# Performance work log

Measured on AMD Instinct MI355X. Metric: run time of the kernel, lower is better.

The kernel has to match this reference:

```python
import math
import jax
import jax.numpy as jnp
from jax import lax
import numpy as np

D_MODEL = 1024
BATCH = 16
SEQ = 4096
DEPTH = 4

CHUNK = 64
BLOCK_Q = 128
N_BRANCH = 4
HEAD_DIM = 64
BRANCH_HEADS = 4
BRANCH_WIDTH = BRANCH_HEADS * HEAD_DIM

LRU_WIDTH = BRANCH_WIDTH
LRU_BLOCKS = BRANCH_HEADS
LRU_BLOCK = LRU_WIDTH // LRU_BLOCKS
LRU_C = 8.0
CONV_W = 4
SB_HEADS = BRANCH_HEADS
SB_WIDTH = BRANCH_WIDTH
GDN_HEADS = BRANCH_HEADS
GDN_WIDTH = BRANCH_WIDTH
RW_HEADS = BRANCH_HEADS
RW_WIDTH = BRANCH_WIDTH
W_LORA = 32
A_LORA = 32
G_LORA = 64
RW_LN_EPS = 64e-5
FFN_DIM = 2816
FFN_CONV_W = 3
EPS = 1e-6

LRU_IN = (LRU_WIDTH, LRU_WIDTH)
SB_IN = (SB_WIDTH, SB_WIDTH, SB_WIDTH)
GDN_IN = (GDN_WIDTH, GDN_WIDTH, GDN_WIDTH, GDN_WIDTH, GDN_HEADS, GDN_HEADS)
RW_IN = (RW_WIDTH, RW_WIDTH, RW_WIDTH, W_LORA, A_LORA, G_LORA)
MIXER_IN = (sum(LRU_IN), sum(SB_IN), sum(GDN_IN), sum(RW_IN))
IN_DIM = sum(MIXER_IN)


def _split(t, widths):
    cuts = [int(v) for v in np.cumsum(widths)[:-1]]
    return jnp.split(t, cuts, axis=-1)


def rms_norm(x, g):
    xf = x.astype(jnp.float32)
    y = xf * lax.rsqrt(jnp.mean(xf * xf, axis=-1, keepdims=True) + EPS)
    return (y * g.astype(jnp.float32)).astype(x.dtype)


def l2_normalize(t):
    return t * lax.rsqrt(jnp.sum(t * t, axis=-1, keepdims=True) + EPS)


def causal_depthwise_conv(x, w):
    width, seq = w.shape[0], x.shape[1]
    xp = jnp.pad(x, ((0, 0), (width - 1, 0), (0, 0)))
    return sum(xp[:, j:j + seq] * w[j] for j in range(width))


def token_shift(x):
    return jnp.pad(x, ((0, 0), (1, 0), (0, 0)))[:, :-1]


def rg_lru_branch(p, conv_w, conv_b, w_r, b_r, w_i, b_i, lam):
    bsz, seq, _ = p.shape
    x_in, y_in = _split(p, LRU_IN)
    u = (causal_depthwise_conv(x_in, conv_w) + conv_b).astype(jnp.float32)
    ub = u.reshape(bsz, seq, LRU_BLOCKS, LRU_BLOCK)
    r = jax.nn.sigmoid(jnp.einsum('bsne,nef->bsnf', ub, w_r.astype(jnp.float32)).reshape(bsz, seq, LRU_WIDTH) + b_r)
    i = jax.nn.sigmoid(jnp.einsum('bsne,nef->bsnf', ub, w_i.astype(jnp.float32)).reshape(bsz, seq, LRU_WIDTH) + b_i)
    log_a = -LRU_C * r * jax.nn.softplus(-lam.astype(jnp.float32))
    a = jnp.exp(log_a)
    b = jnp.sqrt(-jnp.expm1(2.0 * log_a)) * (i * u)

    def combine(e1, e2):
        return (e1[0] * e2[0], e2[0] * e1[1] + e2[1])

    _, h = lax.associative_scan(combine, (a, b), axis=1)
    return (h * jax.nn.gelu(y_in.astype(jnp.float32))).astype(p.dtype)


def stick_breaking_branch(p):
    bsz, seq, _ = p.shape
    q, k, v = [t.reshape(bsz, seq, SB_HEADS, HEAD_DIM).astype(jnp.float32) for t in _split(p, SB_IN)]
    scale = HEAD_DIM ** -0.5
    blocks = []
    for blk in range(seq // BLOCK_Q):
        start, end = blk * BLOCK_Q, (blk + 1) * BLOCK_Q
        z = jnp.einsum('bqhd,bshd->bhqs', q[:, start:end], k[:, :end]) * scale
        t_pos = start + jnp.arange(BLOCK_Q)
        s_pos = jnp.arange(end)
        past = s_pos[None, :] < t_pos[:, None]
        neg_log_keep = jnp.where(past, jax.nn.softplus(z), 0.0)
        between = lax.cumsum(neg_log_keep, axis=3, reverse=True) - neg_log_keep
        weight = jnp.where(past, jnp.exp(jax.nn.log_sigmoid(z) - between), 0.0)
        blocks.append(jnp.einsum('bhqs,bshd->bqhd', weight, v[:, :end]))
    return jnp.concatenate(blocks, axis=1).reshape(bsz, seq, SB_WIDTH).astype(p.dtype)


def chunked_gated_delta_rule(q, k, v, g, beta):
    bsz, seq, nh, dk = q.shape
    dv = v.shape[-1]
    nc = seq // CHUNK

    def chunks(t):
        return t.reshape(bsz, nc, CHUNK, nh, t.shape[-1]).transpose(0, 3, 1, 2, 4)

    q, k, v = chunks(q), chunks(k), chunks(v)
    g = g.reshape(bsz, nc, CHUNK, nh).transpose(0, 3, 1, 2)
    beta = beta.reshape(bsz, nc, CHUNK, nh).transpose(0, 3, 1, 2)
    G = jnp.cumsum(g, axis=-1)
    pos = jnp.arange(CHUNK)
    incl = pos[:, None] >= pos[None, :]
    strict = pos[:, None] > pos[None, :]
    decay = jnp.exp(jnp.where(incl, G[..., :, None] - G[..., None, :], -jnp.inf))
    k_beta = k * beta[..., None]
    lower = jnp.where(strict, jnp.einsum('bhnid,bhnjd->bhnij', k_beta, k) * decay, 0.0)
    rhs = jnp.concatenate([v * beta[..., None], k_beta * jnp.exp(G)[..., None]], axis=-1)
    sol = lax.linalg.triangular_solve(lower + jnp.eye(CHUNK, dtype=lower.dtype), rhs,
                                      left_side=True, lower=True, unit_diagonal=True)
    u_intra, w_state = sol[..., :dv], sol[..., dv:]
    qk = jnp.einsum('bhnid,bhnjd->bhnij', q, k) * decay
    q_dec = q * jnp.exp(G)[..., None]
    G_last = G[..., -1:]
    k_dec = k * jnp.exp(G_last - G)[..., None]
    chunk_decay = jnp.exp(G_last[..., 0])

    def step(state, inp):
        u_i, w_i, qk_i, qd_i, kd_i, cd_i = inp
        u = u_i - jnp.einsum('bhik,bhkv->bhiv', w_i, state)
        o = jnp.einsum('bhik,bhkv->bhiv', qd_i, state) + jnp.einsum('bhij,bhjv->bhiv', qk_i, u)
        state = state * cd_i[..., None, None] + jnp.einsum('bhjk,bhjv->bhkv', kd_i, u)
        return state, o

    xs = tuple(jnp.moveaxis(t, 2, 0) for t in (u_intra, w_state, qk, q_dec, k_dec, chunk_decay))
    _, o = lax.scan(step, jnp.zeros((bsz, nh, dk, dv), q.dtype), xs)
    return o.transpose(1, 0, 3, 2, 4).reshape(bsz, seq, nh, dv)


def gated_deltanet_branch(p, conv_w, a_log, dt_bias, norm_g):
    bsz, seq, _ = p.shape
    q, k, v, z, a_in, b_in = _split(p, GDN_IN)
    qkv = jax.nn.silu(causal_depthwise_conv(jnp.concatenate([q, k, v], axis=-1), conv_w)).astype(jnp.float32)

    def heads(t):
        return t.reshape(bsz, seq, GDN_HEADS, HEAD_DIM)

    q, k, v = [heads(t) for t in jnp.split(qkv, 3, axis=-1)]
    q = l2_normalize(q) * (HEAD_DIM ** -0.5)
    k = l2_normalize(k)
    beta = jax.nn.sigmoid(b_in.astype(jnp.float32))
    g = -jnp.exp(a_log.astype(jnp.float32)) * jax.nn.softplus(a_in.astype(jnp.float32) + dt_bias.astype(jnp.float32))
    o = chunked_gated_delta_rule(q, k, v, g, beta)
    o = o * lax.rsqrt(jnp.mean(o * o, axis=-1, keepdims=True) + EPS) * norm_g.astype(jnp.float32)
    o = o * jax.nn.silu(heads(z.astype(jnp.float32)))
    return o.reshape(bsz, seq, GDN_WIDTH).astype(p.dtype)


def rwkv7_scan(r, w, k, v, kk, a):
    bsz, _, nh, hd = r.shape

    def step(state, inp):
        r_t, w_t, k_t, v_t, kk_t, a_t = inp
        sa = jnp.einsum('bhvk,bhk->bhv', state, -kk_t)
        state = (state * w_t[:, :, None, :] + sa[..., None] * (kk_t * a_t)[:, :, None, :]
                 + v_t[..., None] * k_t[:, :, None, :])
        return state, jnp.einsum('bhvk,bhk->bhv', state, r_t)

    xs = tuple(jnp.moveaxis(t, 1, 0) for t in (r, w, k, v, kk, a))
    _, y = lax.scan(step, jnp.zeros((bsz, nh, hd, hd), r.dtype), xs)
    return jnp.moveaxis(y, 0, 1)


def rwkv7_branch(p, mu, w0, w_up, a0, a_up, g_up, k_k, k_a, r_k, ln_g, ln_b):
    bsz, seq, _ = p.shape
    pf = p.astype(jnp.float32)
    pf = pf + (token_shift(pf) - pf) * mu
    r, k, v, xw, xa, xg = _split(pf, RW_IN)
    w_log = -jax.nn.softplus(-(w0 + jnp.tanh(xw) @ w_up)) - 0.5
    decay = jnp.exp(-jnp.exp(w_log))
    a = jax.nn.sigmoid(a0 + xa @ a_up)
    gate = jax.nn.sigmoid(xg) @ g_up

    def heads(t):
        return t.reshape(bsz, seq, RW_HEADS, HEAD_DIM)

    kk = l2_normalize(heads(k * k_k))
    k = k * (1.0 + (a - 1.0) * k_a)
    r_h, k_h, v_h = heads(r), heads(k), heads(v)
    y = rwkv7_scan(r_h, heads(decay), k_h, v_h, kk, heads(a))
    mean = jnp.mean(y, axis=-1, keepdims=True)
    var = jnp.mean(jnp.square(y - mean), axis=-1, keepdims=True)
    y = ((y - mean) * lax.rsqrt(var + RW_LN_EPS)).reshape(bsz, seq, RW_WIDTH) * ln_g + ln_b
    bonus = jnp.sum(r_h * k_h * r_k, axis=-1, keepdims=True) * v_h
    return ((y + bonus.reshape(bsz, seq, RW_WIDTH)) * gate).astype(p.dtype)


def conv_ffn(h, w_gate, w_up, conv_w, w_down):
    a = causal_depthwise_conv(h @ w_gate, conv_w)
    return (jax.nn.gelu(a) * (h @ w_up)) @ w_down


def setup_inputs(seed: int = 0) -> dict:
    key = jax.random.key(seed)
    keys = iter(jax.random.split(key, 64))
    f32 = jnp.float32
    L, D = DEPTH, D_MODEL

    def nrm(shape, scale):
        return jax.random.normal(next(keys), shape, f32) * scale

    def uni(shape, lo, hi):
        return jax.random.uniform(next(keys), shape, f32, lo, hi)

    x = nrm((BATCH, SEQ, D), 1.0)
    c = nrm((BATCH, D), 1.0)
    s = uni((L, LRU_WIDTH), 0.9, 0.999) ** (1.0 / LRU_C)
    lru_lambda = jnp.log(s) - jnp.log1p(-s)
    dt = jnp.exp(uni((L, GDN_HEADS), math.log(1e-3), math.log(1e-1)))
    gdn_dt_bias = dt + jnp.log(-jnp.expm1(-dt))
    return {
        'x': x,
        'c': c,
        'norm1_g': 1.0 + nrm((L, D), 0.02),
        'norm2_g': 1.0 + nrm((L, D), 0.02),
        'final_g': 1.0 + nrm((D,), 0.02),
        'w_ada': nrm((L, D, 6 * D), D ** -0.5),
        'b_ada': nrm((L, 6 * D), 0.02),
        'w_in': nrm((L, D, IN_DIM), D ** -0.5),
        'lru_conv_w': nrm((L, CONV_W, LRU_WIDTH), CONV_W ** -0.5),
        'lru_conv_b': nrm((L, LRU_WIDTH), 0.02),
        'lru_w_r': nrm((L, LRU_BLOCKS, LRU_BLOCK, LRU_BLOCK), LRU_BLOCK ** -0.5),
        'lru_b_r': nrm((L, LRU_WIDTH), 0.02),
        'lru_w_i': nrm((L, LRU_BLOCKS, LRU_BLOCK, LRU_BLOCK), LRU_BLOCK ** -0.5),
        'lru_b_i': nrm((L, LRU_WIDTH), 0.02),
        'lru_lambda': lru_lambda,
        'gdn_conv_w': nrm((L, CONV_W, 3 * GDN_WIDTH), CONV_W ** -0.5),
        'gdn_a_log': jnp.log(uni((L, GDN_HEADS), 1.0, 16.0)),
        'gdn_dt_bias': gdn_dt_bias,
        'gdn_norm_g': 1.0 + nrm((L, HEAD_DIM), 0.02),
        'rw_mu': uni((L, sum(RW_IN)), 0.0, 1.0),
        'rw_w0': uni((L, RW_WIDTH), -6.0, -1.0),
        'rw_w_up': nrm((L, W_LORA, RW_WIDTH), W_LORA ** -0.5),
        'rw_a0': nrm((L, RW_WIDTH), 0.1),
        'rw_a_up': nrm((L, A_LORA, RW_WIDTH), A_LORA ** -0.5),
        'rw_g_up': nrm((L, G_LORA, RW_WIDTH), G_LORA ** -0.5),
        'rw_k_k': 0.85 + nrm((L, RW_WIDTH), 0.05),
        'rw_k_a': 1.0 + nrm((L, RW_WIDTH), 0.05),
        'rw_r_k': nrm((L, RW_HEADS, HEAD_DIM), 0.1),
# ... rest of the reference not shown
```

## Files before the change

kernel.hip:

```cpp
#include <hip/hip_runtime.h>
#include <hip/hip_cooperative_groups.h>
#include <cstdio>
namespace cg = cooperative_groups;

typedef unsigned short bf16_t;
typedef short bf16x8 __attribute__((ext_vector_type(8)));
typedef short s16x4 __attribute__((ext_vector_type(4)));
typedef float f32x4 __attribute__((ext_vector_type(4)));
typedef float f32x16 __attribute__((ext_vector_type(16)));
typedef unsigned u32x4 __attribute__((ext_vector_type(4)));
#define DI __device__ __forceinline__

constexpr int NTOK = 65536, DM = 1024, SEQ = 4096, PSTR = 3328, FFN = 2816, AUS = 5632;
constexpr int C_LRU_X = 0, C_LRU_Y = 256, C_SB_Q = 512, C_SB_K = 768, C_SB_V = 1024;
constexpr int C_GDN_Q = 1280, C_GDN_Z = 2048, C_GDN_A = 2304, C_GDN_B = 2308, C_RW = 2312;
constexpr float EPSF = 1e-6f;
#ifndef MASK
#define MASK 0x1ffff
#endif
#ifndef REP_M1
#define REP_M1 1
#endif
#ifndef REP_M2
#define REP_M2 1
// ... 348 lines not shown
struct EpiResid {
  static constexpr bool PERM = false;
  const float* xold; float* xnew; const float* modp; const float* bada; int l, gate_idx;
  DI void operator()(const f32x4 (&acc)[2][2][4][2], const Unit& u, int wr, int wc, int fr, int fq) const {
    const int row0 = u.pm * BM + wr * 64 + fr, col0 = u.pn * BM + wc * 32 + 4 * fq;
    const int b = (u.pm * BM) / SEQ;
    f32x4 gv[2][2];
#pragma unroll
    for (int bj = 0; bj < 2; ++bj)
#pragma unroll
      for (int n = 0; n < 2; ++n)
#pragma unroll
        for (int j = 0; j < 4; ++j) gv[bj][n][j] = modv(modp, bada, l, b, gate_idx + col0 + bj * HALF + n * 16 + j);
#pragma unroll
    for (int ai = 0; ai < 2; ++ai)
#pragma unroll
      for (int m = 0; m < 4; ++m) { const size_t ro = (size_t)(row0 + ai * HALF + m * 16) * DM + col0;
#pragma unroll
        for (int bj = 0; bj < 2; ++bj)
#pragma unroll
          for (int n = 0; n < 2; ++n) {
            const f32x4 xo = *(const f32x4*)(xold + ro + bj * HALF + n * 16);
            *(f32x4*)(xnew + ro + bj * HALF + n * 16) = xo + gv[bj][n] * acc[ai][bj][m][n];
          } }
  }
};
struct EpiFfnAct {
  static constexpr bool PERM = true;
  bf16_t* ACT; const bf16_t* APRE; const float* cw;
  DI void operator()(const f32x4 (&acc)[2][2][4][2], const Unit& u, int wr, int wc, int fr, int fq) const {
    const int row0 = u.pm * BM + wr * 64 + fr, col0 = u.pn * BM + wc * 32 + 8 * fq;
#pragma unroll
    for (int ai = 0; ai < 2; ++ai)
#pragma unroll
      for (int m = 0; m < 4; ++m) {
        asm volatile("" ::: "memory");
        const int row = row0 + ai * HALF + m * 16; const int sp = row & (SEQ - 1);
        const bf16_t* ap = APRE + (size_t)row * FFN + col0;
        bf16_t* op = ACT + (size_t)row * FFN + col0;
#pragma unroll
        for (int bj = 0; bj < 2; ++bj) {
          const int c = bj * HALF;
          const bf16x8 z8 = {0, 0, 0, 0, 0, 0, 0, 0};
          const bf16x8 a0 = *(const bf16x8*)(ap + c);
          const bf16x8 a1 = sp >= 1 ? *(const bf16x8*)(ap - FFN + c) : z8;
          const bf16x8 a2 = sp >= 2 ? *(const bf16x8*)(ap - 2 * FFN + c) : z8;
          float o[8];
#pragma unroll
          for (int hh = 0; hh < 2; ++hh) {
            const f32x4 w0 = *(const f32x4*)(cw + col0 + c + 4 * hh), w1 = *(const f32x4*)(cw + FFN + col0 + c + 4 * hh), w2 = *(const f32x4*)(cw + 2 * FFN + col0 + c + 4 * hh);
#pragma unroll
            for (int j = 0; j < 4; ++j) {
              const float cv = w0[j] * bf2f((bf16_t)a2[4 * hh + j]) + w1[j] * bf2f((bf16_t)a1[4 * hh + j]) + w2[j] * bf2f((bf16_t)a0[4 * hh + j]);
              o[4 * hh + j] = geluf_(cv) * acc[ai][bj][m][hh][j];
            }
          }
          u32x4 w; w.x = cvt_pk_bf16(o[0], o[1]); w.y = cvt_pk_bf16(o[2], o[3]); w.z = cvt_pk_bf16(o[4], o[5]); w.w = cvt_pk_bf16(o[6], o[7]);
          *(u32x4*)(op + c) = w;
        }
      }
  }
};
struct EpiGateMix {
  static constexpr bool PERM = true;
  bf16_t* MIX; float* MIX32; const bf16_t* BH; const float* bias;
  DI void operator()(const f32x4 (&acc)[2][2][4][2], const Unit& u, int wr, int wc, int fr, int fq) const {
    const int row0 = u.pm * BM + wr * 64 + fr, col0 = u.pn * BM + wc * 32 + 8 * fq;
    const bool rmw = u.aux > 0, fin = u.aux == 3;
    f32x4 bv[2][2];
#pragma unroll
    for (int bj = 0; bj < 2; ++bj)
#pragma unroll
      for (int n = 0; n < 2; ++n) bv[bj][n] = *(const f32x4*)(bias + u.aux * 1024 + col0 + bj * HALF + 4 * n);
    const f32x4 z4 = {0.f, 0.f, 0.f, 0.f};
    bf16x8 nb[2]; f32x4 nm[2][2];
#define GM_LOAD(it_) { const size_t row_ = (size_t)(row0 + ((it_) >> 2) * HALF + ((it_) & 3) * 16); \
      _Pragma("unroll") for (int bj = 0; bj < 2; ++bj) { nb[bj] = *(const bf16x8*)(BH + row_ * 4096 + u.aux * 1024 + col0 + bj * HALF); \
        nm[bj][0] = rmw ? *(const f32x4*)(MIX32 + row_ * DM + col0 + bj * HALF) : z4; nm[bj][1] = rmw ? *(const f32x4*)(MIX32 + row_ * DM + col0 + bj * HALF + 4) : z4; } }
    GM_LOAD(0);
#pragma unroll
    for (int it = 0; it < 8; ++it) {
      const int ai = it >> 2, m = it & 3;
      bf16x8 cb[2]; f32x4 cm[2][2];
#pragma unroll
      for (int bj = 0; bj < 2; ++bj) { cb[bj] = nb[bj]; cm[bj][0] = nm[bj][0]; cm[bj][1] = nm[bj][1]; }
      if (it + 1 < 8) GM_LOAD(it + 1);
      const size_t ro = (size_t)(row0 + ai * HALF + m * 16) * DM + col0;
#pragma unroll
      for (int bj = 0; bj < 2; ++bj) {
        f32x4 o[2];
#pragma unroll
        for (int hh = 0; hh < 2; ++hh)
#pragma unroll
          for (int j = 0; j < 4; ++j)
            o[hh][j] = sigmoidf_(acc[ai][bj][m][hh][j] + bv[bj][hh][j]) * bf2f((bf16_t)cb[bj][4 * hh + j]) + cm[bj][hh][j];
        if (fin) {
          u32x4 w; w.x = cvt_pk_bf16(o[0][0], o[0][1]); w.y = cvt_pk_bf16(o[0][2], o[0][3]); w.z = cvt_pk_bf16(o[1][0], o[1][1]); w.w = cvt_pk_bf16(o[1][2], o[1][3]);
          *(u32x4*)(MIX + ro + bj * HALF) = w;
        } else {
          *(f32x4*)(MIX32 + ro + bj * HALF) = o[0]; *(f32x4*)(MIX32 + ro + bj * HALF + 4) = o[1];
        }
      }
    }
#undef GM_LOAD
  }
};
}

DI void phase_ffn_act(const Params& p, int l) {
  bf16_t* AU = (bf16_t*)(p.ws + OFF_P);
  const float* cw = p.in[I_FCW] + (size_t)l * 3 * FFN;
  const int nthr = gridDim.x * NTHR;
  for (int run = obid() * NTHR + otid(); run < 1024 * 352; run += nthr) {
    const int ch = run / 352, j8 = run % 352, j0 = j8 * 8;
    float w0[8], w1[8], w2[8];
#pragma unroll
    for (int e = 0; e < 8; ++e) { w0[e] = cw[j0 + e]; w1[e] = cw[FFN + j0 + e]; w2[e] = cw[2 * FFN + j0 + e]; }
    const int t0 = ch * 64, s0 = t0 % SEQ;
    float a1[8], a2[8];
#pragma unroll
    for (int e = 0; e < 8; ++e) { a1[e] = 0.f; a2[e] = 0.f; }
    if (s0 > 0) {
      bf16x8 v1 = *(const bf16x8*)(AU + (size_t)(t0 - 1) * AUS + j0);
      bf16x8 v2 = *(const bf16x8*)(AU + (size_t)(t0 - 2) * AUS + j0);
#pragma unroll
      for (int e = 0; e < 8; ++e) { a1[e] = bf2f((bf16_t)v1[e]); a2[e] = bf2f((bf16_t)v2[e]); }
    }
    for (int t = t0; t < t0 + 64; ++t) {
      bf16x8 va = *(const bf16x8*)(AU + (size_t)t * AUS + j0);
      bf16x8 vu = *(const bf16x8*)(AU + (size_t)t * AUS + FFN + j0);
      float o[8];
#pragma unroll
      for (int e = 0; e < 8; ++e) {
        float a0 = bf2f((bf16_t)va[e]);
        float cv = w0[e] * a2[e] + w1[e] * a1[e] + w2[e] * a0;
        o[e] = geluf_(cv) * bf2f((bf16_t)vu[e]);
        a2[e] = a1[e]; a1[e] = a0;
      }
      uint4 ov = {pack2(o[0], o[1]), pack2(o[2], o[3]), pack2(o[4], o[5]), pack2(o[6], o[7])};
      *(uint4*)(AU + (size_t)t * AUS + FFN + j0) = ov;
    }
  }
}

DI float mixf(bf16_t cur, bf16_t prev, float mu) { const float c = bf2f(cur); return c + (bf2f(prev) - c) * mu; }
DI void rw_prep_item(const Params& p, int l, int item, char* smem) {
  const bf16_t* P = (const bf16_t*)(p.ws + OFF_P);
  bf16_t* RD = (bf16_t*)(p.ws + OFF_L);
  bf16_t* RKK = (bf16_t*)(p.ws + OFF_L + GSZ);
  bf16_t* RA = (bf16_t*)(p.ws + OFF_L + 2 * GSZ);
  bf16_t* RG = (bf16_t*)(p.ws + OFF_L + 3 * GSZ);
  float* BON = (float*)(p.ws + OFF_BON);
  const int b = item >> 6, ct = item & 63;
  const int tid = otid(), lane = tid & 63, wv = tid >> 6, hd = wv & 3, tp = wv >> 2;
  float* st = (float*)smem + wv * 128;
  const int hc = hd * 64 + lane;
  const float* mu = p.in[I_RMU] + (size_t)l * 896;
  float wup[32], aup[32], gup[64];
  {
    const float* wp = p.in[I_RWUP] + (size_t)l * 32 * 256 + hc;
    const float* ap = p.in[I_RAUP] + (size_t)l * 32 * 256 + hc;
    const float* gp = p.in[I_RGUP] + (size_t)l * 64 * 256 + hc;
    asm volatile("" : "+v"(wp), "+v"(ap), "+v"(gp));
#pragma unroll
    for (int j = 0; j < 32; ++j) { wup[j] = wp[j * 256]; aup[j] = ap[j * 256]; }
#pragma unroll
    for (int j = 0; j < 64; ++j) gup[j] = gp[j * 256];
  }
  const float w0c = p.in[I_RW0][l * 256 + hc], a0c = p.in[I_RA0][l * 256 + hc], kkc = p.in[I_RKK][l * 256 + hc],
              kac = p.in[I_RKA][l * 256 + hc], rkc = p.in[I_RRK][l * 256 + hc];
  const float mu_r = mu[hc], mu_k = mu[256 + hc], mu_1 = mu[768 + lane], mu_2 = mu[832 + lane];
  const size_t tok0 = (size_t)b * SEQ + ct * 64 + tp;
  bf16_t nx[8];
#define RWLOAD(i_)                                                                         \
  {                                                                                        \
    const bf16_t* pr_ = P + (tok0 + 2 * (i_)) * PSTR + C_RW;                               \
    nx[0] = pr_[hc]; nx[1] = pr_[256 + hc]; nx[2] = pr_[768 + lane]; nx[3] = pr_[832 + lane]; \
    if (ct * 64 + tp + 2 * (i_) > 0) {                                                     \
      const bf16_t* pp_ = pr_ - PSTR;                                                      \
      nx[4] = pp_[hc]; nx[5] = pp_[256 + hc]; nx[6] = pp_[768 + lane]; nx[7] = pp_[832 + lane]; \
    } else { nx[4] = 0; nx[5] = 0; nx[6] = 0; nx[7] = 0; }                                 \
  }
  RWLOAD(0);
#pragma unroll 1
  for (int i = 0; i < 32; ++i) {
    bf16_t cu[8];
#pragma unroll
    for (int e = 0; e < 8; ++e) cu[e] = nx[e];
    if (i + 1 < 32) RWLOAD(i + 1);
    const float r = mixf(cu[0], cu[4], mu_r), k = mixf(cu[1], cu[5], mu_k), m1 = mixf(cu[2], cu[6], mu_1), m2 = mixf(cu[3], cu[7], mu_2);
    __builtin_amdgcn_wave_barrier();
    st[lane] = lane < 32 ? tanhf_(m1) : m1;
    st[64 + lane] = sigmoidf_(m2);
    __builtin_amdgcn_wave_barrier();
    float wl = w0c, al = a0c, gt = 0.f;
#pragma unroll
    for (int j4 = 0; j4 < 8; ++j4) {
      const f32x4 tx = *(const f32x4*)(st + 4 * j4), xa = *(const f32x4*)(st + 32 + 4 * j4);
#pragma unroll
      for (int e = 0; e < 4; ++e) { wl += tx[e] * wup[4 * j4 + e]; al += xa[e] * aup[4 * j4 + e]; }
    }
#pragma unroll
    for (int j4 = 0; j4 < 16; ++j4) {
      const f32x4 sg = *(const f32x4*)(st + 64 + 4 * j4);
#pragma unroll
      for (int e = 0; e < 4; ++e) gt += sg[e] * gup[4 * j4 + e];
    }
    const float wlog = -softplusf_(-wl) - 0.5f;
    const float ee = __expf(wlog);
    const float dd = 1.f - __expf(-ee);
    const float a = sigmoidf_(al);
    const float kkr = k * kkc;
    const float kp = k * (1.f + (a - 1.f) * kac);
    const float ss = wave_sum(kkr * kkr);
    const float kk = kkr * rsqrtf(ss + EPSF);
    const float bn = wave_sum(r * kp * rkc);
    const size_t tok = tok0 + 2 * i;
    RD[tok * 256 + hc] = f2bf(dd); RKK[tok * 256 + hc] = f2bf(kk); RA[tok * 256 + hc] = f2bf(a); RG[tok * 256 + hc] = f2bf(gt);
    if (lane == 0) BON[tok * 4 + hd] = bn;
  }
#undef RWLOAD
}

DI void rwkv_scan_item(const Params& p, int l, int b, int hd, int half, char* smem) {
  const bf16_t* P = (const bf16_t*)(p.ws + OFF_P);
  bf16_t* O = (bf16_t*)(p.ws + OFF_O);
  const bf16_t* RD = (const bf16_t*)(p.ws + OFF_L);
  const bf16_t* RKK = (const bf16_t*)(p.ws + OFF_L + GSZ);
  const bf16_t* RA = (const bf16_t*)(p.ws + OFF_L + 2 * GSZ);
  float* fb = (float*)smem;
  float* Yb = fb + 2 * 6208;
  const int tid = otid(), lane = tid & 63, wv = tid >> 6;
  const int hc = hd * 64 + lane;
  constexpr int NCH = SEQ / 16;
  float S[8];
#pragma unroll
  for (int j = 0; j < 8; ++j) S[j] = 0.f;
  const int rl = lane >> 3, kq = lane & 7, vloc = (wv & 3) * 8 + rl, vrow = half * 32 + vloc;
  const float* mu = p.in[I_RMU] + (size_t)l * 896;
  const float mu_r = mu[hc], mu_k = mu[256 + hc], mu_v = mu[512 + hc];
  const float kac = p.in[I_RKA][l * 256 + hc];
  const int pw = wv & 3;
  unsigned raw[4][9];
#pragma unroll
  for (int j = 0; j < 4; ++j)
#pragma unroll
    for (int e = 0; e < 9; ++e) raw[j][e] = 0u;
#define RAWLOAD(i_)                                                                                 \
  {                                                                                                 \
    _Pragma("unroll") for (int j = 0; j < 4; ++j) {                                                 \
      const int s_ = (i_) * 16 + pw * 4 + j;                                                        \
      const size_t tok_ = (size_t)b * SEQ + s_;                                                     \
      const bf16_t* pr_ = P + tok_ * PSTR + C_RW;                                                   \
      raw[j][0] = pr_[hc]; raw[j][1] = pr_[256 + hc]; raw[j][2] = pr_[512 + hc];                    \
      if (s_ > 0) { raw[j][3] = (pr_ - PSTR)[hc]; raw[j][4] = (pr_ - PSTR)[256 + hc]; raw[j][5] = (pr_ - PSTR)[512 + hc]; } \
      else { raw[j][3] = 0u; raw[j][4] = 0u; raw[j][5] = 0u; }                                      \
      raw[j][6] = RD[tok_ * 256 + hc]; raw[j][7] = RKK[tok_ * 256 + hc]; raw[j][8] = RA[tok_ * 256 + hc]; \
    }                                                                                               \
  }
#define RBAR() { asm volatile("s_waitcnt lgkmcnt(0)" ::: "memory"); __builtin_amdgcn_s_barrier(); asm volatile("" ::: "memory"); }
  if (wv >= 4) RAWLOAD(0);
#pragma unroll 1
  for (int i = 0; i < NCH + 2; ++i) {
    if (wv >= 4) {
      float* B = fb + (i & 1) * 6208;
      if (i >= 2) {
        const float* Yc = Yb + (i & 1) * 512;
        if (lane < 32) {
#pragma unroll
          for (int j = 0; j < 4; ++j) {
            const int tl = pw * 4 + j;
            const size_t tok = (size_t)b * SEQ + (i - 2) * 16 + tl;
            O[tok * DM + 768 + hd * 64 + half * 32 + lane] = f2bf(Yc[tl * 32 + lane]);
          }
        }
      }
      if (i < NCH) {
#pragma unroll
        for (int j = 0; j < 4; ++j) {
          const int tl = pw * 4 + j;
          const float r = mixf((bf16_t)raw[j][0], (bf16_t)raw[j][3], mu_r), k = mixf((bf16_t)raw[j][1], (bf16_t)raw[j][4], mu_k), v = mixf((bf16_t)raw[j][2], (bf16_t)raw[j][5], mu_v);
          const float w = 1.f - bf2f((bf16_t)raw[j][6]), kk = bf2f((bf16_t)raw[j][7]), a = bf2f((bf16_t)raw[j][8]);
          const float ka = kk * a, kp = k * (1.f + (a - 1.f) * kac);
          const float c1 = wave_sum(ka * r), c2 = wave_sum(kp * r);
          B[tl * 64 + lane] = w; B[1024 + tl * 64 + lane] = kk; B[2048 + tl * 64 + lane] = ka; B[3072 + tl * 64 + lane] = kp;
          B[4096 + tl * 64 + lane] = w * r; B[5120 + tl * 64 + lane] = v;
          if (lane == 0) { B[6144 + tl * 2] = c1; B[6144 + tl * 2 + 1] = c2; }
        }
        if (i + 1 < NCH) RAWLOAD(i + 1);
      }
    } else if (i >= 1 && i <= NCH) {
      const float* B = fb + ((i - 1) & 1) * 6208;
      float* Yc = Yb + ((i - 1) & 1) * 512;
      f32x4 vw[2][10]; float vvv[2]; float2 vsc[2];
#define RWLD(t_, s_)                                                                              \
      { const float* bt_ = B + (t_) * 64 + kq * 8;                                                 \
        _Pragma("unroll") for (int q_ = 0; q_ < 5; ++q_) { vw[s_][2 * q_] = *(const f32x4*)(bt_ + 1024 * q_); vw[s_][2 * q_ + 1] = *(const f32x4*)(bt_ + 1024 * q_ + 4); } \
        vvv[s_] = B[5120 + (t_) * 64 + vrow]; vsc[s_] = *(const float2*)(B + 6144 + (t_) * 2); }
      RWLD(0, 0);
#pragma unroll
      for (int t = 0; t < 16; ++t) {
        const int cs = t & 1;
        if (t + 1 < 16) RWLD(t + 1, cs ^ 1);
        const f32x4 w0 = vw[cs][0], w1 = vw[cs][1], kk0 = vw[cs][2], kk1 = vw[cs][3], ka0 = vw[cs][4], ka1 = vw[cs][5],
                    kp0 = vw[cs][6], kp1 = vw[cs][7], wr0 = vw[cs][8], wr1 = vw[cs][9];
        const float vv = vvv[cs]; const float2 sc = vsc[cs];
        float d0 = 0.f, e0 = 0.f;
#pragma unroll
        for (int j = 0; j < 4; ++j) { d0 += S[j] * kk0[j] + S[j + 4] * kk1[j]; e0 += S[j] * wr0[j] + S[j + 4] * wr1[j]; }
        d0 = reduce8(d0); e0 = reduce8(e0);
        const float sa0 = -d0;
        const float y0 = e0 + sa0 * sc.x + vv * sc.y;
#pragma unroll
        for (int j = 0; j < 4; ++j) {
          S[j] = S[j] * w0[j] + sa0 * ka0[j] + vv * kp0[j]; S[j + 4] = S[j + 4] * w1[j] + sa0 * ka1[j] + vv * kp1[j];
        }
        if (kq == 0) Yc[t * 32 + vloc] = y0;
      }
#undef RWLD
    }
    RBAR();
  }
#undef RAWLOAD
#undef RBAR
}

DI void rwkv_post(const Params& p, int l) {
  const bf16_t* P = (const bf16_t*)(p.ws + OFF_P);
  bf16_t* O = (bf16_t*)(p.ws + OFF_O);
  const bf16_t* RG = (const bf16_t*)(p.ws + OFF_L + 3 * GSZ);
  const float* BON = (const float*)(p.ws + OFF_BON);
  const int tid = otid(), lane = tid & 63, wv = tid >> 6;
  const float* mu = p.in[I_RMU] + (size_t)l * 896;
  const int nw = gridDim.x * 8;
  for (int task0 = (obid() * 8 + wv) * 4; task0 < NTOK * 4; task0 += nw * 4) {
    float yv[4], vv[4], gv[4], bv[4];
#pragma unroll
    for (int q = 0; q < 4; ++q) {
      const int task = task0 + q; const size_t tok = task >> 2; const int hd = task & 3, hc = hd * 64 + lane;
      yv[q] = bf2f(O[tok * DM + 768 + hc]);
      const bf16_t cur = P[tok * PSTR + C_RW + 512 + hc];
      const bf16_t prev = (tok % SEQ) ? P[(tok - 1) * PSTR + C_RW + 512 + hc] : (bf16_t)0;
      vv[q] = mixf(cur, prev, mu[512 + hc]);
      gv[q] = bf2f(RG[tok * 256 + hc]); bv[q] = BON[tok * 4 + hd];
    }
#pragma unroll
    for (int q = 0; q < 4; ++q) {
      const int task = task0 + q; const size_t tok = task >> 2; const int hd = task & 3, hc = hd * 64 + lane;
      const float mean = wave_sum(yv[q]) * (1.f / 64.f);
      const float d = yv[q] - mean;
      const float var = wave_sum(d * d) * (1.f / 64.f);
      const float yn = d * rsqrtf(var + 64e-5f) * p.in[I_RLG][l * 256 + hc] + p.in[I_RLB][l * 256 + hc];
      O[tok * DM + 768 + hc] = f2bf((yn + bv[q] * vv[q]) * gv[q]);
    }
  }
}

DI void sb_item(const Params& p, int item, char* smem) {
  const bf16_t* P = (const bf16_t*)(p.ws + OFF_P);
  bf16_t* O = (bf16_t*)(p.ws + OFF_O);
  const int qt = item & 15, hd = (item >> 4) & 3, b = item >> 6;
  const int tid = otid(), lane = tid & 63, wv = tid >> 6, r = lane & 31, h = lane >> 5;
  bf16_t* Vt = (bf16_t*)(smem + wv * 8704);
  const int q0 = qt * 256 + wv * 32;
  const int sq = q0 + r;
  const size_t tokb = (size_t)b * SEQ;
  bf16x8 qf[4];
#pragma unroll
  for (int ks = 0; ks < 4; ++ks) qf[ks] = *(const bf16x8*)(P + (tokb + sq) * PSTR + C_SB_Q + hd * 64 + ks * 16 + h * 8);
  f32x16 accO[2];
#pragma unroll
  for (int i = 0; i < 16; ++i) { accO[0][i] = 0.f; accO[1][i] = 0.f; }
  float Prun = 1.f;
  bf16x8 kf[2][4];
// ... 390 lines not shown
#pragma unroll
      for (int e = 0; e < 8; ++e) { hh = av[e] * hh + hv[e]; A *= av[e]; }
    }
    for (; k < ct; ++k) { const float a_ = ca[(size_t)k * 256], h_ = chp[(size_t)k * 256]; hh = a_ * hh + h_; A *= a_; }
    XC[(sc * 256 + c) * 2] = A; XC[(sc * 256 + c) * 2 + 1] = hh;
  }
  __syncthreads();
  if (mode == 1) {
    const float h0 = XC[c * 2 + 1], A1 = XC[(256 + c) * 2], h1 = XC[(256 + c) * 2 + 1];
    carry = A1 * h0 + h1;
    if (sc == 1) carry = CA[((size_t)b * 128 + 2 * ct) * 256 + c] * carry + CH[((size_t)b * 128 + 2 * ct) * 256 + c];
  }
  {
    const float cb = p.in[I_LCB][l * 256 + c];
    const float c0 = p.in[I_LCW][(l * 4 + 0) * 256 + c], c1 = p.in[I_LCW][(l * 4 + 1) * 256 + c],
                c2 = p.in[I_LCW][(l * 4 + 2) * 256 + c], c3 = p.in[I_LCW][(l * 4 + 3) * 256 + c];
    for (int t = sc * 32; t < sc * 32 + 32; ++t)
      U[t * 256 + c] = cb + c0 * bf2f(XS[t * 256 + c]) + c1 * bf2f(XS[(t + 1) * 256 + c]) + c2 * bf2f(XS[(t + 2) * 256 + c]) + c3 * bf2f(XS[(t + 3) * 256 + c]);
  }
  __syncthreads();
  {
    const int n = c >> 6, f = c & 63;
    float wr[64], wi[64];
    {
      const float* wrp = p.in[I_LWR] + (((size_t)l * 4 + n) * 64) * 64 + f;
      const float* wip = p.in[I_LWI] + (((size_t)l * 4 + n) * 64) * 64 + f;
      asm volatile("" : "+v"(wrp), "+v"(wip));
#pragma unroll
      for (int e = 0; e < 64; ++e) { wr[e] = wrp[e * 64]; wi[e] = wip[e * 64]; }
    }
    const float br = p.in[I_LBR][l * 256 + c], bi = p.in[I_LBI][l * 256 + c];
    const float lamsp = softplusf_(-p.in[I_LLAM][l * 256 + c]);
    float hl = carry, ac = 1.f;
    for (int t = sc * 32; t < sc * 32 + 32; ++t) {
      float ar = br, ai = bi;
#pragma unroll
      for (int e4 = 0; e4 < 16; ++e4) {
        const f32x4 uu = *(const f32x4*)(U + t * 256 + n * 64 + e4 * 4);
#pragma unroll
        for (int e = 0; e < 4; ++e) { ar += uu[e] * wr[e4 * 4 + e]; ai += uu[e] * wi[e4 * 4 + e]; }
      }
      const float rg = sigmoidf_(ar), ig = sigmoidf_(ai);
      const float la = -8.f * rg * lamsp;
      const float a = __expf(la);
      const float bb = sqrtf(fmaxf(0.f, 1.f - __expf(2.f * la))) * (ig * U[t * 256 + c]);
      hl = a * hl + bb; ac *= a;
      if (mode == 1) {
        const size_t tok = (size_t)b * SEQ + ct * 64 + t;
        const float y = bf2f(P[tok * PSTR + C_LRU_Y + c]);
        O[tok * DM + c] = f2bf(hl * geluf_(y));
      }
    }
    if (mode == 0) {
      const int ck = ct * 2 + sc;
      CA[((size_t)b * 128 + ck) * 256 + c] = ac; CH[((size_t)b * 128 + ck) * 256 + c] = hl;
    }
  }
}


#define XB_TMO      128
#define XB_XCNT(j)  (256  + 64 * (j))
#define XB_XSUB(j)  (1280 + 64 * (j))
#define XB_XGEN(j)  (2304 + 64 * (j))
#define XB_TOP      3328
#define XB_TOPGEN   3392
#define XCD_BAR_WORDS 3456
#define XB_SPIN_CAP (1u << 18)
#define XLAS __attribute__((address_space(3)))
DI unsigned xb_ld(unsigned* p)              { return __hip_atomic_load(p, __ATOMIC_RELAXED, __HIP_MEMORY_SCOPE_AGENT); }
DI unsigned xb_add(unsigned* p, unsigned v) { return __hip_atomic_fetch_add(p, v, __ATOMIC_RELAXED, __HIP_MEMORY_SCOPE_AGENT); }
DI unsigned xb_xcc_id() { return (unsigned)__builtin_amdgcn_s_getreg((3 << 11) | 20) & 0xFu; }
#define XB_SPIN(cond, bar) do { unsigned _sp = 0; while (cond) { __builtin_amdgcn_s_sleep(1); \
    if ((++_sp & 255u) == 0u) { if (xb_ld(&(bar)[XB_TMO])) break; if (_sp > XB_SPIN_CAP) { atomicAdd(&(bar)[XB_TMO], 1u); break; } } } } while (0)
struct XcdBarrier { unsigned* bar; unsigned x; volatile XLAS unsigned* st; };
DI XcdBarrier xcd_barrier_post(unsigned* bar, volatile XLAS unsigned* st) {
  XcdBarrier b; b.bar = bar; b.x = xb_xcc_id(); b.st = st;
  if (threadIdx.x == 0) (void)xb_add(&bar[XB_XCNT(b.x)], 1u);
  return b;
}
DI void xcd_barrier_complete(unsigned* bar, unsigned x, unsigned& nloc, unsigned& nx) {
  const unsigned G = gridDim.x * gridDim.y * gridDim.z;
  unsigned sum, cnt, mine, sp = 0u;
  for (;;) {
    sum = 0u; cnt = 0u; mine = 0u;
#pragma unroll
    for (unsigned j = 0; j < 16; ++j) { const unsigned c = xb_ld(&bar[XB_XCNT(j)]); sum += c; cnt += (c > 0u) ? 1u : 0u; mine = (j == x) ? c : mine; }
    if (sum == G) break;
    __builtin_amdgcn_s_sleep(1);
    if ((++sp & 255u) == 0u) { if (xb_ld(&bar[XB_TMO])) break; if (sp > XB_SPIN_CAP) { atomicAdd(&bar[XB_TMO], 1u); break; } }
  }
  nloc = mine > 0u ? mine : 1u; nx = cnt > 0u ? cnt : 1u;
}
DI void xcd_barrier(const XcdBarrier& b) {
  asm volatile("s_waitcnt vmcnt(0)" ::: "memory");
  __syncthreads();
  if (threadIdx.x == 0) {
    unsigned* bar = b.bar;
    __builtin_amdgcn_s_waitcnt(0);
    unsigned nloc = b.st[0], nx = b.st[1];
    if (nloc == 0u) { xcd_barrier_complete(bar, b.x, nloc, nx); b.st[0] = nloc; b.st[1] = nx; }
    const unsigned old = xb_add(&bar[XB_XSUB(b.x)], 1u);
    const unsigned gen = old / nloc;
    if (old + 1u == (gen + 1u) * nloc) {
      __builtin_amdgcn_fence(__ATOMIC_RELEASE, "agent");
      asm volatile("s_waitcnt vmcnt(0)" ::: "memory");
      const unsigned og = xb_add(&bar[XB_TOP], 1u);
      const unsigned tg = og / nx;
      if (og + 1u == (tg + 1u) * nx) xb_add(&bar[XB_TOPGEN], 1u);
      else XB_SPIN(xb_ld(&bar[XB_TOPGEN]) == tg, bar);
      __builtin_amdgcn_fence(__ATOMIC_ACQUIRE, "agent");
      xb_add(&bar[XB_XGEN(b.x)], 1u);
      asm volatile("s_waitcnt vmcnt(0)" ::: "memory");
    } else {
      XB_SPIN(xb_ld(&bar[XB_XGEN(b.x)]) == gen, bar);
      __builtin_amdgcn_fence(__ATOMIC_ACQUIRE, "agent");
      asm volatile("s_waitcnt vmcnt(0)" ::: "memory");
    }
  }
  __syncthreads();
}

__global__ void __launch_bounds__(NTHR) mega(Params p) {
  extern __shared__ __attribute__((aligned(16))) char smem[];
  cg::grid_group grid = cg::this_grid();
  const int tid = threadIdx.x;
  bf16_t* H = (bf16_t*)(p.ws + OFF_H);
  bf16_t* PB = (bf16_t*)(p.ws + OFF_P);
  PG_LAS unsigned char* lds = (PG_LAS unsigned char*)smem;
  volatile XLAS unsigned* xst = (volatile XLAS unsigned*)(smem + 131072);
  if (tid < 2) xst[tid] = 0u;
  __syncthreads();
  const XcdBarrier xb = xcd_barrier_post((unsigned*)(p.ws + OFF_BAR), xst);

  for (int rep = 0; rep < REP_MISC; ++rep) {
  if (MASK & 1) phase_mod(p, smem);
  grid.sync();
  }
  for (int l = 0; l < 4; ++l) {
    const float* xcur = (l == 0) ? p.in[I_X] : p.out;
    for (int rep = 0; rep < REP_MISC; ++rep) {
    if (MASK & 2) phase_convert(p, l, smem);
    if (MASK & 4) phase_norm(p, xcur, p.in[I_N1G] + l * 1024, l, 1024, 0, H, nullptr);
    xcd_barrier(xb);
    }
    for (int rep = 0; rep < REP_G; ++rep) {
    if (MASK & 8) { pg::Order<1> S; S.init(NTOK, PSTR, gridDim.x, blockIdx.x); pg::EpiBf16<0> E{PB, PSTR, nullptr};
      pg::gemm_phase(lds, H, DM, (const bf16_t*)(p.ws + OFF_WIN), 1024, S, E); }
    xcd_barrier(xb);
    }
    for (int rep = 0; rep < REP_M1; ++rep) {
    for (int it = blockIdx.x; it < 5120; it += gridDim.x) {
      if (it < 2048) { if (MASK & 32) gdn_intra_item(p, l, it, smem); }
      else if (it < 3072) { if (MASK & 64) sb_item(p, it - 2048, smem); }
      else if (it < 4096) { if (MASK & 128) lru_item(p, l, it - 3072, smem, 0); }
      else { if (MASK & 16) rw_prep_item(p, l, it - 4096, smem); }
      __syncthreads();
    }
    xcd_barrier(xb);
    }
    for (int rep = 0; rep < REP_M2; ++rep) {
    if (blockIdx.x < 128) {
      if (MASK & 16) rwkv_scan_item(p, l, blockIdx.x >> 3, (blockIdx.x >> 1) & 3, blockIdx.x & 1, smem);
    } else {
      if (blockIdx.x < 192) { if (MASK & 256) gdn_rec_item(p, l, (blockIdx.x - 128) >> 2, (blockIdx.x - 128) & 3, smem); }
      unsigned* ctr = (unsigned*)(p.ws + OFF_CTR) + l * 4 + rep;
      volatile int* slot = (volatile int*)(smem + 110016);
      for (;;) {
        __syncthreads();
        if (tid == 0) *slot = (int)atomicAdd(ctr, 1u);
        __syncthreads();
        const int it = *slot;
        if (it >= 1024) break;
        if (MASK & 512) lru_item(p, l, it, smem, 1);
      }
    }
    xcd_barrier(xb);
    }
    for (int rep = 0; rep < REP_G; ++rep) {
    for (int half = 0; half < 2; ++half) {
      bf16_t* BH = (bf16_t*)(p.ws + OFF_P + 134217728);
      if (half == 0 && rep == 0) { if (MASK & 16) rwkv_post(p, l); xcd_barrier(xb); }
      if (MASK & 1024) { pg::Order<1> S; S.init(NTOK / 2, 4096, gridDim.x, blockIdx.x, 0, 0, 2, 512); pg::EpiBf16<0> E{BH, 4096, nullptr};
        pg::gemm_phase(lds, (const bf16_t*)(p.ws + OFF_O) + (size_t)half * 32768 * DM, DM, (const bf16_t*)(p.ws + OFF_WBR), 256, S, E); }
      xcd_barrier(xb);
      if (MASK & 1024) { pg::Order<4> S; S.init(NTOK / 2, 1024, gridDim.x, blockIdx.x, 0, 2097152); pg::EpiGateMix E{PB + (size_t)half * 32768 * DM, (float*)(p.ws + OFF_G), BH, p.in[I_BGATE] + (size_t)l * 4096};
        pg::gemm_phase(lds, H + (size_t)half * 32768 * DM, DM, (const bf16_t*)(p.ws + OFF_WG), 1024, S, E); }
      xcd_barrier(xb);
    }
    }
    if (MASK & 2048) { pg::Order<1> S; S.init(NTOK, 1024, gridDim.x, blockIdx.x); pg::EpiResid E{xcur, p.out, (const float*)(p.ws + OFF_MODP), p.in[I_BADA], l, 2048};
      pg::gemm_phase(lds, PB, DM, (const bf16_t*)(p.ws + OFF_WO), 1024, S, E); }
    xcd_barrier(xb);
    for (int rep = 0; rep < REP_MISC; ++rep) {
    if (MASK & 4096) phase_norm(p, p.out, p.in[I_N2G] + l * 1024, l, 4096, 3072, H, nullptr);
    xcd_barrier(xb);
    }
    for (int rep = 0; rep < REP_G; ++rep) {
    if (MASK & 8192) { pg::Order<1> S; S.init(NTOK, FFN, gridDim.x, blockIdx.x); pg::EpiBf16<0> E{PB, FFN, nullptr};
      pg::gemm_phase(lds, H, DM, (const bf16_t*)(p.ws + OFF_WF), 1024, S, E); }
    xcd_barrier(xb);
    if (MASK & 8192) { pg::Order<1> S; S.init(NTOK, FFN, gridDim.x, blockIdx.x); pg::EpiFfnAct E{PB + (size_t)NTOK * FFN, PB, p.in[I_FCW] + (size_t)l * 3 * FFN};
      pg::gemm_phase(lds, H, DM, (const bf16_t*)(p.ws + OFF_WF) + (size_t)FFN * 1024, 1024, S, E); }
    xcd_barrier(xb);
    }
    if (MASK & 32768) { pg::Order<1> S; S.init(NTOK, 1024, gridDim.x, blockIdx.x); pg::EpiResid E{p.out, p.out, (const float*)(p.ws + OFF_MODP), p.in[I_BADA], l, 5120};
      pg::gemm_phase(lds, PB + (size_t)NTOK * FFN, FFN, (const bf16_t*)(p.ws + OFF_WD), FFN, S, E); }
    xcd_barrier(xb);
  }
  if (MASK & 65536) phase_norm(p, p.out, p.in[I_FG], 0, 0, 0, nullptr, p.out);
}

extern "C" void kernel_launch(void* const* d_in, const int* in_sizes, int n_in,
                              void* d_out, int out_size, void* d_ws, size_t ws_size,
                              hipStream_t stream) {
  if (ws_size < WS_NEED || n_in < 38) { fprintf(stderr, "workspace too small: %zu < %zu\n", ws_size, (size_t)WS_NEED); return; }
  (void)hipFuncSetAttribute((const void*)mega, hipFuncAttributeMaxDynamicSharedMemorySize, SMEM_BYTES);
  int dev = 0, cus = 0, per_cu = 0;
  (void)hipGetDevice(&dev);
  (void)hipDeviceGetAttribute(&cus, hipDeviceAttributeMultiprocessorCount, dev);
  (void)hipOccupancyMaxActiveBlocksPerMultiprocessor(&per_cu, mega, NTHR, SMEM_BYTES);
  if (per_cu < 1 || cus < 1) { fprintf(stderr, "occupancy query failed (%d, %d)\n", per_cu, cus); return; }
  if (cus > 256) cus = 256;
  const int grid_blocks = cus;
  Params p{};
  for (int i = 0; i < 38; ++i) p.in[i] = (const float*)d_in[i];
  p.out = (float*)d_out; p.ws = (char*)d_ws;
  (void)hipMemsetAsync((char*)d_ws + OFF_BAR, 0, XCD_BAR_WORDS * 4, stream);
  void* args[] = {&p};
  hipError_t e = hipLaunchCooperativeKernel((void*)mega, dim3(grid_blocks), dim3(NTHR), args, SMEM_BYTES, stream);
  if (e != hipSuccess) fprintf(stderr, "cooperative launch failed: %s (grid %d)\n", hipGetErrorString(e), grid_blocks);
}
```

Baseline: 21.43 ms.

## Compute RWKV LoRA projections with MFMA and move stick-breaking items to scan phase

The RWKV-7 prep item now stages the token-shifted LoRA inputs in LDS as bf16 and computes the w/a/g LoRA up-projections with 32x32 bf16 MFMA instructions, replacing the per-wave scalar FMA loops. Norms and bonus sums are reduced with shuffles across 32 lanes. Separately, stick-breaking attention items leave the first mixer phase and join the dynamic work queue of the second phase, where they run alongside the LRU scan on blocks that are not busy with the RWKV/GDN recurrence. The LoRA inputs and weights are rounded to bf16 instead of staying in fp32, which reduces precision, and the new schedule depends on the atomic-counter load balancing.

```diff
diff --git a/kernel.hip b/kernel.hip
--- a/kernel.hip
+++ b/kernel.hip
@@ -524,74 +524,118 @@
   bf16_t* RG = (bf16_t*)(p.ws + OFF_L + 3 * GSZ);
   float* BON = (float*)(p.ws + OFF_BON);
   const int b = item >> 6, ct = item & 63;
-  const int tid = otid(), lane = tid & 63, wv = tid >> 6, hd = wv & 3, tp = wv >> 2;
-  float* st = (float*)smem + wv * 128;
-  const int hc = hd * 64 + lane;
+  const int tid = otid(), lane = tid & 63, wv = tid >> 6, hd = wv & 3, mi = wv >> 2, r = lane & 31, h = lane >> 5;
+  bf16_t* TX = (bf16_t*)smem;
+  bf16_t* XA = TX + 64 * 40;
+  bf16_t* SG = XA + 64 * 40;
   const float* mu = p.in[I_RMU] + (size_t)l * 896;
-  float wup[32], aup[32], gup[64];
+  const size_t tok0 = (size_t)b * SEQ + ct * 64;
+  bf16x8 bw[2][2], ba[2][2], bg[2][4];
   {
-    const float* wp = p.in[I_RWUP] + (size_t)l * 32 * 256 + hc;
-    const float* ap = p.in[I_RAUP] + (size_t)l * 32 * 256 + hc;
-    const float* gp = p.in[I_RGUP] + (size_t)l * 64 * 256 + hc;
+    const float* wp = p.in[I_RWUP] + (size_t)l * 32 * 256 + hd * 64 + r;
+    const float* ap = p.in[I_RAUP] + (size_t)l * 32 * 256 + hd * 64 + r;
+    const float* gp = p.in[I_RGUP] + (size_t)l * 64 * 256 + hd * 64 + r;
     asm volatile("" : "+v"(wp), "+v"(ap), "+v"(gp));
 #pragma unroll
-    for (int j = 0; j < 32; ++j) { wup[j] = wp[j * 256]; aup[j] = ap[j * 256]; }
-#pragma unroll
-    for (int j = 0; j < 64; ++j) gup[j] = gp[j * 256];
-  }
-  const float w0c = p.in[I_RW0][l * 256 + hc], a0c = p.in[I_RA0][l * 256 + hc], kkc = p.in[I_RKK][l * 256 + hc],
-              kac = p.in[I_RKA][l * 256 + hc], rkc = p.in[I_RRK][l * 256 + hc];
-  const float mu_r = mu[hc], mu_k = mu[256 + hc], mu_1 = mu[768 + lane], mu_2 = mu[832 + lane];
-  const size_t tok0 = (size_t)b * SEQ + ct * 64 + tp;
-  bf16_t nx[8];
-#define RWLOAD(i_)                                                                         \
-  {                                                                                        \
-    const bf16_t* pr_ = P + (tok0 + 2 * (i_)) * PSTR + C_RW;                               \
-    nx[0] = pr_[hc]; nx[1] = pr_[256 + hc]; nx[2] = pr_[768 + lane]; nx[3] = pr_[832 + lane]; \
-    if (ct * 64 + tp + 2 * (i_) > 0) {                                                     \
-      const bf16_t* pp_ = pr_ - PSTR;                                                      \
-      nx[4] = pp_[hc]; nx[5] = pp_[256 + hc]; nx[6] = pp_[768 + lane]; nx[7] = pp_[832 + lane]; \
-    } else { nx[4] = 0; nx[5] = 0; nx[6] = 0; nx[7] = 0; }                                 \
-  }
-  RWLOAD(0);
-#pragma unroll 1
-  for (int i = 0; i < 32; ++i) {
-    bf16_t cu[8];
-#pragma unroll
-    for (int e = 0; e < 8; ++e) cu[e] = nx[e];
-    if (i + 1 < 32) RWLOAD(i + 1);
-    const float r = mixf(cu[0], cu[4], mu_r), k = mixf(cu[1], cu[5], mu_k), m1 = mixf(cu[2], cu[6], mu_1), m2 = mixf(cu[3], cu[7], mu_2);
-    __builtin_amdgcn_wave_barrier();
-    st[lane] = lane < 32 ? tanhf_(m1) : m1;
-    st[64 + lane] = sigmoidf_(m2);
-    __builtin_amdgcn_wave_barrier();
-    float wl = w0c, al = a0c, gt = 0.f;
-#pragma unroll
-    for (int j4 = 0; j4 < 8; ++j4) {
-      const f32x4 tx = *(const f32x4*)(st + 4 * j4), xa = *(const f32x4*)(st + 32 + 4 * j4);
-#pragma unroll
-      for (int e = 0; e < 4; ++e) { wl += tx[e] * wup[4 * j4 + e]; al += xa[e] * aup[4 * j4 + e]; }
-    }
-#pragma unroll
-    for (int j4 = 0; j4 < 16; ++j4) {
-      const f32x4 sg = *(const f32x4*)(st + 64 + 4 * j4);
-#pragma unroll
-      for (int e = 0; e < 4; ++e) gt += sg[e] * gup[4 * j4 + e];
-    }
-    const float wlog = -softplusf_(-wl) - 0.5f;
-    const float ee = __expf(wlog);
-    const float dd = 1.f - __expf(-ee);
-    const float a = sigmoidf_(al);
-    const float kkr = k * kkc;
-    const float kp = k * (1.f + (a - 1.f) * kac);
-    const float ss = wave_sum(kkr * kkr);
-    const float kk = kkr * rsqrtf(ss + EPSF);
-    const float bn = wave_sum(r * kp * rkc);
-    const size_t tok = tok0 + 2 * i;
-    RD[tok * 256 + hc] = f2bf(dd); RKK[tok * 256 + hc] = f2bf(kk); RA[tok * 256 + hc] = f2bf(a); RG[tok * 256 + hc] = f2bf(gt);
-    if (lane == 0) BON[tok * 4 + hd] = bn;
-  }
-#undef RWLOAD
+    for (int ni = 0; ni < 2; ++ni) {
+#pragma unroll
+      for (int ks = 0; ks < 2; ++ks) {
+        unsigned uw[4], ua[4];
+#pragma unroll
+        for (int j2 = 0; j2 < 4; ++j2) {
+          const int k = 16 * ks + 8 * h + 2 * j2;
+          uw[j2] = pack2(wp[k * 256 + 32 * ni], wp[(k + 1) * 256 + 32 * ni]);
+          ua[j2] = pack2(ap[k * 256 + 32 * ni], ap[(k + 1) * 256 + 32 * ni]);
+        }
+        uint4 t1 = {uw[0], uw[1], uw[2], uw[3]}, t2 = {ua[0], ua[1], ua[2], ua[3]};
+        bw[ni][ks] = __builtin_bit_cast(bf16x8, t1); ba[ni][ks] = __builtin_bit_cast(bf16x8, t2);
+      }
+#pragma unroll
+      for (int ks = 0; ks < 4; ++ks) {
+        unsigned ug[4];
+#pragma unroll
+        for (int j2 = 0; j2 < 4; ++j2) { const int k = 16 * ks + 8 * h + 2 * j2; ug[j2] = pack2(gp[k * 256 + 32 * ni], gp[(k + 1) * 256 + 32 * ni]); }
+        uint4 t3 = {ug[0], ug[1], ug[2], ug[3]};
+        bg[ni][ks] = __builtin_bit_cast(bf16x8, t3);
+      }
+    }
+  }
+#pragma unroll 4
+  for (int i = 0; i < 16; ++i) {
+    const int e = tid + NTHR * i; const int t = e >> 7, f = e & 127;
+    const bf16_t* pr = P + (tok0 + t) * PSTR + C_RW + 768 + f;
+    const bf16_t cur = pr[0];
+    const bf16_t prev = (ct * 64 + t > 0) ? (pr - PSTR)[0] : (bf16_t)0;
+    const float m = mixf(cur, prev, mu[768 + f]);
+    if (f < 32) TX[t * 40 + f] = f2bf(tanhf_(m));
+    else if (f < 64) XA[t * 40 + f - 32] = f2bf(m);
+    else SG[t * 72 + f - 64] = f2bf(sigmoidf_(m));
+  }
+  __syncthreads();
+  f32x16 cw[2], ca[2], cg[2];
+#pragma unroll
+  for (int ni = 0; ni < 2; ++ni)
+#pragma unroll
+    for (int i = 0; i < 16; ++i) { cw[ni][i] = 0.f; ca[ni][i] = 0.f; cg[ni][i] = 0.f; }
+#pragma unroll
+  for (int ks = 0; ks < 2; ++ks) {
+    const bf16x8 atx = *(const bf16x8*)(TX + (32 * mi + r) * 40 + 16 * ks + 8 * h);
+    const bf16x8 axa = *(const bf16x8*)(XA + (32 * mi + r) * 40 + 16 * ks + 8 * h);
+#pragma unroll
+    for (int ni = 0; ni < 2; ++ni) { cw[ni] = mfma32(atx, bw[ni][ks], cw[ni]); ca[ni] = mfma32(axa, ba[ni][ks], ca[ni]); }
+  }
+#pragma unroll
+  for (int ks = 0; ks < 4; ++ks) {
+    const bf16x8 asg = *(const bf16x8*)(SG + (32 * mi + r) * 72 + 16 * ks + 8 * h);
+#pragma unroll
+    for (int ni = 0; ni < 2; ++ni) cg[ni] = mfma32(asg, bg[ni][ks], cg[ni]);
+  }
+  float ss[16], bn[16];
+#pragma unroll
+  for (int i = 0; i < 16; ++i) { ss[i] = 0.f; bn[i] = 0.f; }
+#pragma unroll
+  for (int ni = 0; ni < 2; ++ni) {
+    const int hc = hd * 64 + 32 * ni + r;
+    const float w0c = p.in[I_RW0][l * 256 + hc], a0c = p.in[I_RA0][l * 256 + hc], kkc = p.in[I_RKK][l * 256 + hc],
+                kac = p.in[I_RKA][l * 256 + hc], rkc = p.in[I_RRK][l * 256 + hc], mu_r = mu[hc], mu_k = mu[256 + hc];
+#pragma unroll
+    for (int i = 0; i < 16; ++i) {
+      const int tl = 32 * mi + crow(i, h);
+      const size_t tok = tok0 + tl;
+      const bf16_t* pr = P + tok * PSTR + C_RW + hc;
+      const bool hp = (ct * 64 + tl) > 0;
+      const float rr = mixf(pr[0], hp ? (pr - PSTR)[0] : (bf16_t)0, mu_r);
+      const float k = mixf(pr[256], hp ? (pr - PSTR)[256] : (bf16_t)0, mu_k);
+      const float wl = w0c + cw[ni][i];
+      const float wlog = -softplusf_(-wl) - 0.5f;
+      const float dd = 1.f - __expf(-__expf(wlog));
+      const float a = sigmoidf_(a0c + ca[ni][i]);
+      const float kkr = k * kkc;
+      const float kp = k * (1.f + (a - 1.f) * kac);
+      ss[i] += kkr * kkr; bn[i] += rr * kp * rkc;
+      cw[ni][i] = kkr;
+      RD[tok * 256 + hc] = f2bf(dd); RA[tok * 256 + hc] = f2bf(a); RG[tok * 256 + hc] = f2bf(cg[ni][i]);
+    }
+  }
+#pragma unroll
+  for (int i = 0; i < 16; ++i) {
+#pragma unroll
+    for (int o = 1; o < 32; o <<= 1) { ss[i] += __shfl_xor(ss[i], o); bn[i] += __shfl_xor(bn[i], o); }
+    ss[i] = rsqrtf(ss[i] + EPSF);
+  }
+#pragma unroll
+  for (int ni = 0; ni < 2; ++ni) {
+    const int hc = hd * 64 + 32 * ni + r;
+#pragma unroll
+    for (int i = 0; i < 16; ++i) {
+      const size_t tok = tok0 + 32 * mi + crow(i, h);
+      RKK[tok * 256 + hc] = f2bf(cw[ni][i] * ss[i]);
+    }
+  }
+  if (r == 0) {
+#pragma unroll
+    for (int i = 0; i < 16; ++i) BON[(tok0 + 32 * mi + crow(i, h)) * 4 + hd] = bn[i];
+  }
 }
 
 DI void rwkv_scan_item(const Params& p, int l, int b, int hd, int half, char* smem) {
@@ -1288,7 +1332,7 @@
     for (int rep = 0; rep < REP_M1; ++rep) {
     for (int it = blockIdx.x; it < 5120; it += gridDim.x) {
       if (it < 2048) { if (MASK & 32) gdn_intra_item(p, l, it, smem); }
-      else if (it < 3072) { if (MASK & 64) sb_item(p, it - 2048, smem); }
+      else if (it < 3072) { }
       else if (it < 4096) { if (MASK & 128) lru_item(p, l, it - 3072, smem, 0); }
       else { if (MASK & 16) rw_prep_item(p, l, it - 4096, smem); }
       __syncthreads();
@@ -1307,8 +1351,9 @@
         if (tid == 0) *slot = (int)atomicAdd(ctr, 1u);
         __syncthreads();
         const int it = *slot;
-        if (it >= 1024) break;
-        if (MASK & 512) lru_item(p, l, it, smem, 1);
+        if (it >= 2048) break;
+        if (it < 1024) { if (MASK & 64) sb_item(p, it, smem); }
+        else { if (MASK & 512) lru_item(p, l, it - 1024, smem, 1); }
       }
     }
     xcd_barrier(xb);
```

Measured after the change: 20.71 ms. 3.4% less time.
